# Performance work log

Measured on AMD Instinct MI355X. Metric: run time of the kernel, lower is better.

The kernel has to match this reference:

```python
import jax
import jax.numpy as jnp
from jax import lax

D_MODEL = 1024
BATCH = 2
SEQ = 8192
DEPTH = 2

GRID_W = 64
CTX_LEN = 256
N_MOD = 9
D_FF = ((8 * D_MODEL // 3 + 127) // 128) * 128
EPS = 1e-6

N_GROUPS = 4
GROUP_W = D_MODEL // N_GROUPS
MIX_W = N_GROUPS * GROUP_W

CONV_K = 31
LN_EPS = 1e-5
LRU_BLOCKS = 4
LRU_CONV_K = 4
LRU_C = 8.0
RWKV_HEAD = 64
RWKV_HEADS = GROUP_W // RWKV_HEAD
DECAY_LORA = 64
AAA_LORA = 64
GATE_LORA = 128
GN_EPS = 64e-5
QK_NOPE = 64
QK_ROPE = 32
V_HEAD = 64
MLA_HEADS = GROUP_W // V_HEAD
Q_LORA = 256
KV_LORA = 128
ROPE_BASE = 10000.0
Q_BLOCK = 128
SM_SCALE = (QK_NOPE + QK_ROPE) ** -0.5

A_COLS = 2 * GROUP_W
B_COLS = 2 * GROUP_W
C_COLS = 3 * GROUP_W + DECAY_LORA + AAA_LORA + GATE_LORA
D_COLS = Q_LORA + KV_LORA + QK_ROPE
IN_COLS = A_COLS + B_COLS + C_COLS + D_COLS
IN_SPLITS = (A_COLS, A_COLS + B_COLS, A_COLS + B_COLS + C_COLS)
RWKV_SPLITS = (GROUP_W, 2 * GROUP_W, 3 * GROUP_W, 3 * GROUP_W + DECAY_LORA,
               3 * GROUP_W + DECAY_LORA + AAA_LORA)


def rms_norm(x, gain=None):
    xf = x.astype(jnp.float32)
    y = xf * lax.rsqrt(jnp.mean(xf * xf, axis=-1, keepdims=True) + EPS)
    if gain is not None:
        y = y * gain.astype(jnp.float32)
    return y.astype(x.dtype)


def layer_norm(x, gain, bias):
    xf = x.astype(jnp.float32)
    mu = jnp.mean(xf, axis=-1, keepdims=True)
    var = jnp.mean(jnp.square(xf - mu), axis=-1, keepdims=True)
    y = (xf - mu) * lax.rsqrt(var + LN_EPS)
    return (y * gain.astype(jnp.float32) + bias.astype(jnp.float32)).astype(x.dtype)


def group_norm_heads(y, gain, bias):
    yf = y.astype(jnp.float32)
    mu = jnp.mean(yf, axis=-1, keepdims=True)
    var = jnp.mean(jnp.square(yf - mu), axis=-1, keepdims=True)
    yn = (yf - mu) * lax.rsqrt(var + GN_EPS)
    g = gain.astype(jnp.float32).reshape(RWKV_HEADS, RWKV_HEAD)
    b = bias.astype(jnp.float32).reshape(RWKV_HEADS, RWKV_HEAD)
    return (yn * g + b).astype(y.dtype)


def l2_normalize(t):
    tf = t.astype(jnp.float32)
    return (tf * lax.rsqrt(jnp.maximum(jnp.sum(tf * tf, axis=-1, keepdims=True), 1e-24))).astype(t.dtype)


def modulate(x, shift, scale):
    return rms_norm(x) * (1 + scale) + shift


def swiglu(h, w13, w2):
    gate, up = jnp.split(h @ w13, 2, axis=-1)
    return (jax.nn.silu(gate) * up) @ w2


def depthwise_conv(x, w, b, pad_left, pad_right):
    y = lax.conv_general_dilated(
        x, w[:, None, :].astype(x.dtype), window_strides=(1,),
        padding=((pad_left, pad_right),), dimension_numbers=('NWC', 'WIO', 'NWC'),
        feature_group_count=x.shape[-1])
    return y + b


def token_shift(u, mu_prev, mu_next):
    zero = jnp.zeros_like(u[:, :1])
    prev = jnp.concatenate([zero, u[:, :-1]], axis=1)
    nxt = jnp.concatenate([u[:, 1:], zero], axis=1)
    return u + mu_prev * (prev - u) + mu_next * (nxt - u)


def linear_scan(a, b, h0, reverse):
    def combine(e1, e2):
        a1, b1 = e1
        a2, b2 = e2
        return a1 * a2, a2 * b1 + b2
    a_cum, h = lax.associative_scan(combine, (a, b), reverse=reverse, axis=1)
    return h + a_cum * h0[:, None, :]


def wkv7_scan(r, decay, k, v, kk, b, s0, reverse):
    def step(s, inp):
        r_t, w_t, k_t, v_t, kk_t, b_t = inp
        sa = jnp.einsum('bhvk,bhk->bhv', s, kk_t)
        s = s * w_t[:, :, None, :] - sa[..., None] * b_t[:, :, None, :] + v_t[..., None] * k_t[:, :, None, :]
        return s, jnp.einsum('bhvk,bhk->bhv', s, r_t)
    xs = tuple(jnp.moveaxis(t, 1, 0) for t in (r, decay, k, v, kk, b))
    s_final, ys = lax.scan(step, s0, xs, reverse=reverse)
    return jnp.moveaxis(ys, 0, 1), s_final


def axial_rope_tables(t_len, dtype):
    t = jnp.arange(t_len, dtype=jnp.int32)
    rows = (t // GRID_W).astype(jnp.float32)
    cols = (t % GRID_W).astype(jnp.float32)
    n_freq = QK_ROPE // 4
    inv_freq = ROPE_BASE ** (-jnp.arange(n_freq, dtype=jnp.float32) / n_freq)
    ang = jnp.stack([rows[:, None] * inv_freq, cols[:, None] * inv_freq], axis=1)
    ang = jnp.concatenate([ang, ang], axis=-1).reshape(t_len, QK_ROPE)
    return jnp.cos(ang).astype(dtype), jnp.sin(ang).astype(dtype)


def apply_rope(x, cos, sin):
    xs = x.reshape(x.shape[:-1] + (2, 2, QK_ROPE // 4))
    rot = jnp.stack([-xs[..., 1, :], xs[..., 0, :]], axis=-2).reshape(x.shape)
    return x * cos + rot * sin


def conformer_conv(u, dw_w, dw_b, ln_g, ln_b):
    val, gate = jnp.split(u, 2, axis=-1)
    z = val * jax.nn.sigmoid(gate)
    z = depthwise_conv(z, dw_w, dw_b, CONV_K // 2, CONV_K // 2)
    return jax.nn.silu(layer_norm(z, ln_g, ln_b))


def rglru_mixer(u, uc, need_ctx_out, conv_w, conv_b, w_a, b_a, w_x, b_x, lam):
    pad_l = LRU_CONV_K // 2
    pad_r = LRU_CONV_K - 1 - pad_l

    def prepare(v):
        xb, gb = jnp.split(v, 2, axis=-1)
        return depthwise_conv(xb, conv_w, conv_b, pad_l, pad_r), gb

    def gates(xv, d):
        xh = xv.reshape(xv.shape[:-1] + (LRU_BLOCKS, GROUP_W // LRU_BLOCKS))
        r = jax.nn.sigmoid(jnp.einsum('bthi,hij->bthj', xh, w_a[d]).reshape(xv.shape) + b_a[d])
        i = jax.nn.sigmoid(jnp.einsum('bthi,hij->bthj', xh, w_x[d]).reshape(xv.shape) + b_x[d])
        log_a = -LRU_C * r * jax.nn.softplus(-lam[d])
        return jnp.exp(log_a), jnp.sqrt(-jnp.expm1(2 * log_a)) * (i * xv)

    xl, gl = prepare(u)
    xc, gc = prepare(uc)
    outs_l, outs_c = [], []
    for d, rev in ((0, False), (1, True)):
        a_c, b_c = gates(xc, d)
        h_c = linear_scan(a_c, b_c, jnp.zeros_like(xc[:, 0]), rev)
        h_final = h_c[:, 0] if rev else h_c[:, -1]
        a_l, b_l = gates(xl, d)
        outs_l.append(linear_scan(a_l, b_l, h_final, rev))
        outs_c.append(h_c)
    y_l = (outs_l[0] + outs_l[1]) * jax.nn.gelu(gl)
    y_c = (outs_c[0] + outs_c[1]) * jax.nn.gelu(gc) if need_ctx_out else None
    return y_l, y_c


def rwkv7_mixer(u, uc, need_ctx_out, mu_prev, mu_next, w0, w_up, a0, a_up, g_up,
                k_k, k_a, r_k, gn_g, gn_b):
    def heads(t):
        return t.reshape(t.shape[:-1] + (RWKV_HEADS, RWKV_HEAD))

    def prepare(v):
        v = token_shift(v, mu_prev, mu_next)
        r, k, val, wd, ad, gd = jnp.split(v, RWKV_SPLITS, axis=-1)
        return heads(r), k, heads(val), jnp.tanh(wd), ad, gd, l2_normalize(heads(k * k_k))

    def run(p, d, reverse, s0):
        r, k, v, wd, ad, _, kk = p
        decay = jnp.exp(-jnp.exp(-jax.nn.softplus(-(w0[d] + wd @ w_up[d])) - 0.5))
        a = jax.nn.sigmoid(a0[d] + ad @ a_up[d])
        k_d = heads(k * (1 + (a - 1) * k_a))
        y, s = wkv7_scan(r, heads(decay), k_d, v, kk, kk * heads(a), s0, reverse)
        bonus = jnp.sum(r * k_d * r_k, axis=-1, keepdims=True) * v
        return y, bonus, s

    def readout(p, ys, bonuses):
        g = jax.nn.sigmoid(p[5]) @ g_up
        o = group_norm_heads(ys[0] + ys[1], gn_g, gn_b) + bonuses[0] + bonuses[1]
        return o.reshape(o.shape[:-2] + (GROUP_W,)) * g

    p_l = prepare(u)
    p_c = prepare(uc)
    s0 = jnp.zeros((u.shape[0], RWKV_HEADS, RWKV_HEAD, RWKV_HEAD), u.dtype)
    ys_l, bs_l, ys_c, bs_c = [], [], [], []
    for d, rev in ((0, False), (1, True)):
        y_c, b_c, s_c = run(p_c, d, rev, s0)
        y_l, b_l, _ = run(p_l, d, rev, s_c)
        ys_l.append(y_l)
        bs_l.append(b_l)
        ys_c.append(y_c)
        bs_c.append(b_c)
    out_l = readout(p_l, ys_l, bs_l)
    out_c = readout(p_c, ys_c, bs_c) if need_ctx_out else None
    return out_l, out_c


def mla_mixer(u, uc, need_ctx_out, q_norm, w_uq, kv_norm, w_ukv, cos, sin):
    def queries(v):
        cq = v[..., :Q_LORA]
        return (rms_norm(cq, q_norm) @ w_uq).reshape(v.shape[:2] + (MLA_HEADS, QK_NOPE + QK_ROPE))

    def keys_values(v):
        ckv = v[..., Q_LORA:Q_LORA + KV_LORA]
        k_rope = v[..., Q_LORA + KV_LORA:]
        kv = (rms_norm(ckv, kv_norm) @ w_ukv).reshape(v.shape[:2] + (MLA_HEADS, QK_NOPE + V_HEAD))
        return kv[..., :QK_NOPE], kv[..., QK_NOPE:], k_rope

    def assemble_k(k_nope, k_rope):
        k_rope = jnp.broadcast_to(k_rope[:, :, None, :], k_nope.shape[:-1] + (QK_ROPE,))
        return jnp.concatenate([k_nope, k_rope], axis=-1)

    def attend(q, k, v):
        s = jnp.einsum('bqhd,bkhd->bhqk', q, k, preferred_element_type=jnp.float32) * SM_SCALE
        p = jax.nn.softmax(s, axis=-1).astype(v.dtype)
        return jnp.einsum('bhqk,bkhd->bqhd', p, v)

    q = queries(u)
    q = jnp.concatenate([q[..., :QK_NOPE],
                         apply_rope(q[..., QK_NOPE:], cos[:, None, :], sin[:, None, :])], axis=-1)
    k_nope, v, k_rope = keys_values(u)
    k = assemble_k(k_nope, apply_rope(k_rope, cos, sin))
    k_nope_c, v_c, k_rope_c = keys_values(uc)
    k_c = assemble_k(k_nope_c, k_rope_c)
    k_all = jnp.concatenate([k, k_c], axis=1)
    v_all = jnp.concatenate([v, v_c], axis=1)
    bsz, t_len = q.shape[0], q.shape[1]
    q_blocks = jnp.moveaxis(q.reshape(bsz, t_len // Q_BLOCK, Q_BLOCK, MLA_HEADS, QK_NOPE + QK_ROPE), 1, 0)
    o = lax.map(lambda qb: attend(qb, k_all, v_all), q_blocks)
    o = jnp.moveaxis(o, 0, 1).reshape(bsz, t_len, MLA_HEADS * V_HEAD)
    o_c = None
    if need_ctx_out:
        o_c = attend(queries(uc), k_c, v_c).reshape(bsz, uc.shape[1], MLA_HEADS * V_HEAD)
    return o, o_c


def setup_inputs(seed: int = 0) -> dict:
    key = jax.random.key(seed)
    keys = list(jax.random.split(key, 48))

    def nrm(shape, scale):
        return jax.random.normal(keys.pop(), shape, jnp.float32) * scale

# ... rest of the reference not shown
```

## Files before the change

kernel.hip:

```cpp
#include <hip/hip_runtime.h>
#include <hip/hip_cooperative_groups.h>
#include <cstdio>
#include <cstdint>
namespace cg = cooperative_groups;
namespace pg8 {
#define PG8_LAS __attribute__((address_space(3)))
typedef unsigned short bf16_t;
typedef short bf16x8 __attribute__((ext_vector_type(8)));
typedef float f32x4 __attribute__((ext_vector_type(4)));
typedef unsigned u32x4 __attribute__((ext_vector_type(4)));
constexpr int BM = 256, BK = 64, HALF = 128, HTB = HALF * BK * 2  , STAGE_BYTES = 8 * HTB, NXCD = 8, WGM = 8;

__host__ __device__ __forceinline__ int lds_byte(int r, int c) { const int st = (r >> 4) * 2 + (c >> 5), rr = r & 15, cc = c & 31, ob = rr * 64 + cc * 2; return st * 1024 + (ob ^ (((ob >> 9) & 1) << 5)); }
__host__ __device__ __forceinline__ void stage_rc(int b, int& R, int& C) { const int st = b / 1024, sb = b % 1024, swz = sb ^ (((sb >> 9) & 1) << 5); R = (st >> 1) * 16 + swz / 64; C = (st & 1) * 32 + (swz % 64) / 2; }
__host__ __device__ __forceinline__ int perm32(int rho) { const int n = rho >> 4, i = rho & 15; return 8 * (i >> 2) + 4 * n + (i & 3); }

struct Unit { int pm, pn; };
struct Gemm { const bf16_t* A; const bf16_t* Bt; int M, N, K; };

struct StaticOrder {
    int nM, nN, nwg, G, c;
    __host__ __device__ void init(int M, int N, int G_, int c_) { nM = M / BM; nN = N / BM; nwg = nM * nN; G = G_; c = c_; }
    __host__ __device__ bool next(int i, Unit& u) const {
        const long L = (long)i * G + c; if (L >= nwg) return false;
// ... 534 lines not shown
    const int lane = tid & 63, wave = tid >> 6, fr = lane & 15, fq = lane >> 4;
    const int bh = b * 4 + h;
    constexpr int KSTR = 104, VSTR = 72, KBUF = 64 * KSTR, VBUF = 64 * VSTR;
    bf16* Ks = (bf16*)lds;
    bf16* Vs = (bf16*)lds + 2 * KBUF;
    const int qw = q0 + wave * 32;
    bf16x8 qf[2][3];
#pragma unroll
    for (int qt = 0; qt < 2; ++qt)
#pragma unroll
        for (int ks = 0; ks < 3; ++ks) qf[qt][ks] = *(const bf16x8*)(QB + ((size_t)bh * TT + qw + qt * 16 + fr) * 96 + ks * 32 + fq * 8);
    float mrun[2] = {-1e30f, -1e30f}, lrun[2] = {0.f, 0.f};
    f32x4 o[4][2];
#pragma unroll
    for (int dt = 0; dt < 4; ++dt)
#pragma unroll
        for (int qt = 0; qt < 2; ++qt) o[dt][qt] = (f32x4){0.f, 0.f, 0.f, 0.f};
    const v4u* kg = (const v4u*)(KB + ((size_t)bh * TT + key_lo) * 96);
    const bf16* vg = VT + ((size_t)bh * 64 + (tid >> 3)) * TT + key_lo + (tid & 7) * 8;
    const int kc0 = tid, kc1 = 512 + tid;
    const int ko0 = (kc0 / 12) * KSTR + (kc0 % 12) * 8, ko1 = (kc1 / 12) * KSTR + (kc1 % 12) * 8, vo = (tid >> 3) * VSTR + (tid & 7) * 8;
    v4u rk0, rk1 = {0u, 0u, 0u, 0u}, rv;
    rk0 = kg[kc0]; if (tid < 256) rk1 = kg[kc1]; rv = *(const v4u*)vg;
    *(v4u*)(Ks + ko0) = rk0; if (tid < 256) *(v4u*)(Ks + ko1) = rk1; *(v4u*)(Vs + vo) = rv;
    __syncthreads();
    for (int kt = 0; kt < nkt; ++kt) {
        const int cur = kt & 1;
        if (kt + 1 < nkt) { const v4u* kn = kg + (size_t)(kt + 1) * 768; rk0 = kn[kc0]; if (tid < 256) rk1 = kn[kc1]; rv = *(const v4u*)(vg + (kt + 1) * 64); }
        const bf16* kb = Ks + cur * KBUF; const bf16* vb = Vs + cur * VBUF;
        f32x4 st[4][2];
#pragma unroll
        for (int k4 = 0; k4 < 4; ++k4) {
            st[k4][0] = (f32x4){0.f, 0.f, 0.f, 0.f}; st[k4][1] = st[k4][0];
#pragma unroll
            for (int ks = 0; ks < 3; ++ks) { const bf16x8 kf = *(const bf16x8*)(kb + (k4 * 16 + fr) * KSTR + ks * 32 + fq * 8);
                st[k4][0] = __builtin_amdgcn_mfma_f32_16x16x32_bf16(kf, qf[0][ks], st[k4][0], 0, 0, 0);
                st[k4][1] = __builtin_amdgcn_mfma_f32_16x16x32_bf16(kf, qf[1][ks], st[k4][1], 0, 0, 0); }
        }
        bf16x8 pb[2][2];
#pragma unroll
        for (int qt = 0; qt < 2; ++qt) {
            float mx = st[0][qt][0];
#pragma unroll
            for (int k4 = 0; k4 < 4; ++k4)
#pragma unroll
                for (int j = 0; j < 4; ++j) mx = fmaxf(mx, st[k4][qt][j]);
            mx = fmaxf(mx, __shfl_xor(mx, 16)); mx = fmaxf(mx, __shfl_xor(mx, 32));
            const float mn = fmaxf(mrun[qt], mx), alpha = __builtin_amdgcn_exp2f(mrun[qt] - mn); mrun[qt] = mn;
            float ls = 0.f;
#pragma unroll
            for (int k4 = 0; k4 < 4; ++k4)
#pragma unroll
                for (int j = 0; j < 4; ++j) { const float p = __builtin_amdgcn_exp2f(st[k4][qt][j] - mn); st[k4][qt][j] = p; ls += p; }
            lrun[qt] = lrun[qt] * alpha + ls;
#pragma unroll
            for (int dt = 0; dt < 4; ++dt) o[dt][qt] *= alpha;
#pragma unroll
            for (int u = 0; u < 2; ++u) { v4u w;
                w.x = pg8::cvt_pk_bf16(st[2 * u][qt][0], st[2 * u][qt][1]); w.y = pg8::cvt_pk_bf16(st[2 * u][qt][2], st[2 * u][qt][3]);
                w.z = pg8::cvt_pk_bf16(st[2 * u + 1][qt][0], st[2 * u + 1][qt][1]); w.w = pg8::cvt_pk_bf16(st[2 * u + 1][qt][2], st[2 * u + 1][qt][3]);
                pb[u][qt] = __builtin_bit_cast(bf16x8, w); }
        }
#pragma unroll
        for (int dt = 0; dt < 4; ++dt)
#pragma unroll
            for (int u = 0; u < 2; ++u) {
                const v2u lo = *(const v2u*)(vb + (dt * 16 + fr) * VSTR + 32 * u + 4 * fq), hi = *(const v2u*)(vb + (dt * 16 + fr) * VSTR + 32 * u + 16 + 4 * fq);
                v4u vw; vw.x = lo.x; vw.y = lo.y; vw.z = hi.x; vw.w = hi.y;
                const bf16x8 va = __builtin_bit_cast(bf16x8, vw);
                o[dt][0] = __builtin_amdgcn_mfma_f32_16x16x32_bf16(va, pb[u][0], o[dt][0], 0, 0, 0);
                o[dt][1] = __builtin_amdgcn_mfma_f32_16x16x32_bf16(va, pb[u][1], o[dt][1], 0, 0, 0);
            }
        if (kt + 1 < nkt) { const int nb = cur ^ 1; *(v4u*)(Ks + nb * KBUF + ko0) = rk0; if (tid < 256) *(v4u*)(Ks + nb * KBUF + ko1) = rk1; *(v4u*)(Vs + nb * VBUF + vo) = rv; }
        __syncthreads();
    }
#pragma unroll
    for (int qt = 0; qt < 2; ++qt) {
        float lt = lrun[qt]; lt += __shfl_xor(lt, 16); lt += __shfl_xor(lt, 32);
        const float inv = 1.f / lt;
        const int q = qw + qt * 16 + fr;
        const size_t row = q < TLEN ? (size_t)b * TLEN + q : (size_t)NLAT + b * CTXL + (q - TLEN);
#pragma unroll
        for (int dt = 0; dt < 4; ++dt) { const f32x4 v = o[dt][qt] * inv; v2u w; w.x = pk2(v[0], v[1]); w.y = pk2(v[2], v[3]);
            *(v2u*)(Y + row * DM + 768 + h * 64 + dt * 16 + fq * 4) = w; }
    }
}
__device__ __forceinline__ void lru_prefix(int bd, int tid) {
    unsigned char* ws = karg_ws();
    if (tid >= 256) return;
    const int ch = tid, b = bd >> 1, d = bd & 1;
    const float* SA = (const float*)(ws + M_SEGA); const float* SB = (const float*)(ws + M_SEGB); float* H0 = (float*)(ws + M_H0);
    const int ctile0 = 512 + b * 8, ltile0 = b * 256;
    float hst = 0.f;
#pragma unroll 8
    for (int i = 0; i < 8; ++i) { const int j = ctile0 + (d ? 7 - i : i); const size_t o = (size_t)(j * 2 + d) * 256 + ch; H0[o] = hst; hst = SA[o] * hst + SB[o]; }
#pragma unroll 16
    for (int i = 0; i < 256; ++i) { const int j = ltile0 + (d ? 255 - i : i); const size_t o = (size_t)(j * 2 + d) * 256 + ch; H0[o] = hst; hst = SA[o] * hst + SB[o]; }
}
__device__ __forceinline__ void lru_rescan(const Args& a, int l, unsigned char* lds, int tile, int tid) {
    unsigned char* ws = karg_ws();
    const int ch = tid & 255, d = tid >> 8;
    const int row0 = tile * 32;
    float hst = ((const float*)(ws + M_H0))[(size_t)(tile * 2 + d) * 256 + ch];
    const float lam = IN(22)[(l * 2 + d) * 256 + ch];
    const float cch = -8.f * log1pf(__expf(-lam));
    const bf16* LR = (const bf16*)(ws + M_LR0 + (size_t)d * A8); const bf16* LIX = (const bf16*)(ws + M_LIX0 + (size_t)d * A8);
    float* hs = (float*)lds;
#pragma unroll 16
    for (int tt = 0; tt < 32; ++tt) { const int t = d ? 31 - tt : tt; const size_t o = (size_t)(row0 + t) * 256 + ch;
        const float al = __expf(cch * bf2f(LR[o])); const float bb = sqrtf(fmaxf(1.f - al * al, 0.f)) * bf2f(LIX[o]);
        hst = al * hst + bb; hs[(d * 32 + t) * 256 + ch] = hst; }
    __syncthreads();
    const bf16* U = (const bf16*)(ws + OFF_HU); bf16* Y = (bf16*)(ws + OFF_XMY);
#pragma unroll 8
    for (int tt = 0; tt < 16; ++tt) { const int t = d * 16 + tt;
        const float y = (hs[t * 256 + ch] + hs[(32 + t) * 256 + ch]) * geluf_(bf2f(U[(size_t)(row0 + t) * UC + 768 + ch]));
        Y[(size_t)(row0 + t) * DM + 256 + ch] = (bf16)f2bf(y); }
    __syncthreads();
}
__device__ __forceinline__ void phase_m2(const Args& a, int l, unsigned char* lds, int G, int bid, int tid) {
    unsigned char* ws = karg_ws();
    const bf16* QB = (const bf16*)(ws + M_QB); const bf16* KB = (const bf16*)(ws + M_KB); const bf16* VT = (const bf16*)(ws + M_VT);
    bf16* Y = (bf16*)(ws + OFF_XMY);
    const int nunits = (l == 0) ? 264 : 256;
    for (int u = bid; u < nunits; u += G) {
        if (u < 256) attn_unit(lds, QB, KB, VT, Y, u >> 7, (u >> 5) & 3, (u & 31) * 256, 0, 132, tid);
        else attn_unit(lds, QB, KB, VT, Y, (u - 256) >> 2, (u - 256) & 3, TLEN, TLEN, 4, tid);
    }
    if (bid < 4) lru_prefix(bid, tid);
}

__device__ __forceinline__ void phase_m3(const Args& a, int l, unsigned char* lds, int G, int bid, int tid) {
    unsigned char* ws = karg_ws();
    const bf16* U = (const bf16*)(ws + OFF_HU);
    const int lane = tid & 63, ch = tid & 255, part = tid >> 8;
    const float* mup = IN(23) + l * 1024; const float* mun = IN(24) + l * 1024;
    bf16* RR = (bf16*)(ws + M_RR); bf16* KKo = (bf16*)(ws + M_KK); bf16* VV = (bf16*)(ws + M_VV); bf16* GC = (bf16*)(ws + M_GC);
    float* kl = (float*)lds;
    float* kkn = (float*)(lds + 32768);
    bf16* twb = (bf16*)(lds + 65536);
    bf16* tab = (bf16*)(lds + 70144);
    bf16* tgb = (bf16*)(lds + 74752);
    for (int tile = bid; tile < NTILE; tile += G) {
        const TileInfo ti = tile_info(tile);
        const int row0 = tile * 32;
        lru_rescan(a, l, lds, tile, ltid());
        {
            const int tid2 = ltid(); const int chunk = tid2 & 127, tg8 = tid2 >> 7, c0 = chunk * 8;
            const bf16* ub = U + (size_t)row0 * UC + 1024 + c0;
            v4u rw[10];
#pragma unroll
            for (int q = 0; q < 10; ++q) { const int tl = tg8 * 8 + q - 1; const int t = ti.t0 + tl;
                rw[q] = (t >= 0 && t < ti.seqlen) ? *(const v4u*)(ub + (ptrdiff_t)tl * UC) : (v4u){0u, 0u, 0u, 0u}; }
            const f32x4 mp0 = *(const f32x4*)(mup + c0), mp1 = *(const f32x4*)(mup + c0 + 4), mn0 = *(const f32x4*)(mun + c0), mn1 = *(const f32x4*)(mun + c0 + 4);
            const float mp[8] = {mp0[0], mp0[1], mp0[2], mp0[3], mp1[0], mp1[1], mp1[2], mp1[3]}, mn[8] = {mn0[0], mn0[1], mn0[2], mn0[3], mn1[0], mn1[1], mn1[2], mn1[3]};
#pragma unroll
            for (int q = 0; q < 8; ++q) { const int tl = tg8 * 8 + q; float ts[8];
#pragma unroll
                for (int e = 0; e < 8; ++e) { const unsigned wm = rw[q][e >> 1], w0 = rw[q + 1][e >> 1], wn = rw[q + 2][e >> 1];
                    const float um = (e & 1) ? __uint_as_float(wm & 0xffff0000u) : __uint_as_float(wm << 16);
                    const float u0 = (e & 1) ? __uint_as_float(w0 & 0xffff0000u) : __uint_as_float(w0 << 16);
                    const float un = (e & 1) ? __uint_as_float(wn & 0xffff0000u) : __uint_as_float(wn << 16);
                    ts[e] = u0 + mp[e] * (um - u0) + mn[e] * (un - u0); }
                if (chunk >= 32 && chunk < 64) { float* kp = kl + tl * 256 + (c0 - 256); *(f32x4*)kp = (f32x4){ts[0], ts[1], ts[2], ts[3]}; *(f32x4*)(kp + 4) = (f32x4){ts[4], ts[5], ts[6], ts[7]}; }
                else {
                    if (chunk >= 96 && chunk < 104) {
#pragma unroll
                        for (int e = 0; e < 8; ++e) ts[e] = tanhf_(ts[e]); }
                    if (chunk >= 112) {
#pragma unroll
                        for (int e = 0; e < 8; ++e) ts[e] = sigm(ts[e]); }
                    v4u o; o.x = pk2(ts[0], ts[1]); o.y = pk2(ts[2], ts[3]); o.z = pk2(ts[4], ts[5]); o.w = pk2(ts[6], ts[7]);
                    if (chunk < 32) *(v4u*)(RR + (size_t)(row0 + tl) * 256 + c0) = o;
                    else if (chunk < 96) *(v4u*)(VV + (size_t)(row0 + tl) * 256 + (c0 - 512)) = o;
                    else if (chunk < 104) *(v4u*)(twb + tl * 72 + (c0 - 768)) = o;
                    else if (chunk < 112) *(v4u*)(tab + tl * 72 + (c0 - 832)) = o;
                    else *(v4u*)(tgb + tl * 136 + (c0 - 896)) = o; }
            }
        }
        __syncthreads();
        {
            const int tid2 = ltid(); const int ch = tid2 & 255, pt = tid2 >> 8; const float kkc = IN(30)[l * 256 + ch];
#pragma unroll 4
            for (int q = 0; q < 16; ++q) { const int t = pt * 16 + q; const float kr = kl[t * 256 + ch] * kkc; const float nrm = wave_sum(kr * kr);
                const float kk = kr * rsqrtf(fmaxf(nrm, 1e-24f)); kkn[t * 256 + ch] = kk; KKo[(size_t)(row0 + t) * 256 + ch] = (bf16)f2bf(kk); }
        }
        __syncthreads();
        {
            const int tid2 = ltid(); const int ln = tid2 & 63, wv = __builtin_amdgcn_readfirstlane(tid2 >> 6), fr = ln & 15, fq = ln >> 4;
            const bf16* WUPt = (const bf16*)(ws + W_WUP); const bf16* AUPt = (const bf16*)(ws + W_AUP); const bf16* GUPt = (const bf16*)(ws + W_GUP);
            bf16x8 aw[2][2], aa[2][2];
#pragma unroll
            for (int mt = 0; mt < 2; ++mt)
#pragma unroll
                for (int ks = 0; ks < 2; ++ks) { aw[mt][ks] = *(const bf16x8*)(twb + (mt * 16 + fr) * 72 + ks * 32 + fq * 8); aa[mt][ks] = *(const bf16x8*)(tab + (mt * 16 + fr) * 72 + ks * 32 + fq * 8); }
#pragma unroll 1
            for (int dn = 0; dn < 4; ++dn) { const int d = dn >> 1, nt = wv * 2 + (dn & 1), ch = nt * 16 + fr;
                f32x4 cw[2], ca[2];
#pragma unroll
                for (int mt = 0; mt < 2; ++mt) { cw[mt] = (f32x4){0.f, 0.f, 0.f, 0.f}; ca[mt] = cw[mt]; }
#pragma unroll
                for (int ks = 0; ks < 2; ++ks) { const bf16x8 bw = *(const bf16x8*)(WUPt + ((size_t)d * 256 + ch) * 64 + ks * 32 + fq * 8), ba = *(const bf16x8*)(AUPt + ((size_t)d * 256 + ch) * 64 + ks * 32 + fq * 8);
#pragma unroll
                    for (int mt = 0; mt < 2; ++mt) { cw[mt] = __builtin_amdgcn_mfma_f32_16x16x32_bf16(aw[mt][ks], bw, cw[mt], 0, 0, 0); ca[mt] = __builtin_amdgcn_mfma_f32_16x16x32_bf16(aa[mt][ks], ba, ca[mt], 0, 0, 0); } }
                const float w0 = IN(25)[(l * 2 + d) * 256 + ch], a0 = IN(27)[(l * 2 + d) * 256 + ch], kac = IN(31)[l * 256 + ch];
                float* WW = (float*)(ws + M_WW) + (size_t)d * NR * 256; bf16* BB = (bf16*)(ws + M_BB + (size_t)d * A8); bf16* KD = (bf16*)(ws + M_KD + (size_t)d * A8);
#pragma unroll
                for (int mt = 0; mt < 2; ++mt)
#pragma unroll
                    for (int j = 0; j < 4; ++j) { const int t = mt * 16 + fq * 4 + j; const size_t o = (size_t)(row0 + t) * 256 + ch;
                        const float e = sigm(w0 + cw[mt][j]) * 0.6065306597126334f;
                        const float av = sigm(a0 + ca[mt][j]);
                        WW[o] = __expf(-e);
                        KD[o] = (bf16)f2bf(kl[t * 256 + ch] * (1.f + (av - 1.f) * kac));
                        BB[o] = (bf16)f2bf(kkn[t * 256 + ch] * av); }
            }
#pragma unroll 1
            for (int nl = 0; nl < 2; ++nl) { const int ch = (wv * 2 + nl) * 16 + fr;
                f32x4 cg[2] = {(f32x4){0.f, 0.f, 0.f, 0.f}, (f32x4){0.f, 0.f, 0.f, 0.f}};
#pragma unroll
                for (int ks = 0; ks < 4; ++ks) { const bf16x8 bg = *(const bf16x8*)(GUPt + (size_t)ch * 128 + ks * 32 + fq * 8);
#pragma unroll
                    for (int mt = 0; mt < 2; ++mt) { const bf16x8 ag = *(const bf16x8*)(tgb + (mt * 16 + fr) * 136 + ks * 32 + fq * 8); cg[mt] = __builtin_amdgcn_mfma_f32_16x16x32_bf16(ag, bg, cg[mt], 0, 0, 0); } }
#pragma unroll
                for (int mt = 0; mt < 2; ++mt)
#pragma unroll
                    for (int j = 0; j < 4; ++j) GC[(size_t)(row0 + mt * 16 + fq * 4 + j) * 256 + ch] = (bf16)f2bf(cg[mt][j]);
            }
        }
        __syncthreads();
    }
}

typedef const unsigned cu32;
typedef const float cf32;
__device__ __forceinline__ int chain_row(int b, int d, int tau) {
    return tau < CTXL ? (NLAT + b * CTXL + (d ? CTXL - 1 - tau : tau)) : (b * TLEN + (d ? TLEN - 1 - (tau - CTXL) : (tau - CTXL)));
}
template <int MODE>
__device__ __forceinline__ void rwkv_steps(float (&S)[64], int b, int h, int d, int tau0, int n, unsigned char* ws, int lane, float* wl) {
    const bf16* KKp = (const bf16*)(ws + M_KK); const bf16* RRp = (const bf16*)(ws + M_RR); const bf16* VVp = (const bf16*)(ws + M_VV);
    const float* WWp = (const float*)(ws + M_WW) + (size_t)d * NR * 256; const bf16* BBp = (const bf16*)(ws + M_BB + (size_t)d * A8); const bf16* KDp = (const bf16*)(ws + M_KD + (size_t)d * A8);
    float* YS = (float*)(ws + M_YS) + (size_t)d * NR * 256;
    float pk, pw, pb, pkd = 0.f, pr = 0.f, pv = 0.f; size_t poff;
#define RWKV_LOAD(s_) do { poff = (size_t)chain_row(b, d, tau0 + (s_)) * 256 + h * 64 + lane; pk = bf2f(KKp[poff]); pw = WWp[poff]; pb = bf2f(BBp[poff]); \
        if (MODE != 1) { pkd = bf2f(KDp[poff]); pv = bf2f(VVp[poff]); } if (MODE == 2) pr = bf2f(RRp[poff]); } while (0)
    RWKV_LOAD(0);
    for (int s = 0; s < n; ++s) {
        float* buf = wl + (s & 1) * 320;
        buf[lane] = pk; buf[64 + lane] = pw; buf[128 + lane] = pb;
        if (MODE != 1) buf[192 + lane] = pkd;
        if (MODE == 2) buf[256 + lane] = pr;
        const float vv = pv; const size_t yoff = poff;
        if (s + 1 < n) RWKV_LOAD(s + 1);
        float sa0 = 0.f, sa1 = 0.f, sa2 = 0.f, sa3 = 0.f;
#pragma unroll
        for (int i = 0; i < 64; i += 4) { const f32x4 k4 = *(const f32x4*)(buf + i);
            sa0 += S[i] * k4[0]; sa1 += S[i + 1] * k4[1]; sa2 += S[i + 2] * k4[2]; sa3 += S[i + 3] * k4[3]; }
        const float nsa = -((sa0 + sa1) + (sa2 + sa3));
        float y0 = 0.f, y1 = 0.f, y2 = 0.f, y3 = 0.f;
#pragma unroll
        for (int i = 0; i < 64; i += 4) { const f32x4 w4 = *(const f32x4*)(buf + 64 + i), b4 = *(const f32x4*)(buf + 128 + i);
            f32x4 t = nsa * b4;
            if (MODE != 1) { const f32x4 kd4 = *(const f32x4*)(buf + 192 + i); t += vv * kd4; }
            S[i] = S[i] * w4[0] + t[0]; S[i + 1] = S[i + 1] * w4[1] + t[1]; S[i + 2] = S[i + 2] * w4[2] + t[2]; S[i + 3] = S[i + 3] * w4[3] + t[3];
            if (MODE == 2) { const f32x4 r4 = *(const f32x4*)(buf + 256 + i); y0 += S[i] * r4[0]; y1 += S[i + 1] * r4[1]; y2 += S[i + 2] * r4[2]; y3 += S[i + 3] * r4[3]; } }
        if (MODE == 2) YS[yoff] = (y0 + y1) + (y2 + y3);
    }
#undef RWKV_LOAD
}
typedef float f32x2 __attribute__((ext_vector_type(2)));
__device__ __forceinline__ void rwkv_pass1(f32x2 (&SL)[32], f32x2 (&SI)[32], int b, int h, int d, int tau0, int n, unsigned char* ws, int lane, float* wl) {
    const bf16* KKp = (const bf16*)(ws + M_KK); const bf16* VVp = (const bf16*)(ws + M_VV); const bf16* RRp = (const bf16*)(ws + M_RR);
    const float* WWp = (const float*)(ws + M_WW) + (size_t)d * NR * 256; const bf16* BBp = (const bf16*)(ws + M_BB + (size_t)d * A8); const bf16* KDp = (const bf16*)(ws + M_KD + (size_t)d * A8);
    float* YS = (float*)(ws + M_YS) + (size_t)d * NR * 256; float* PR = (float*)(ws + M_PR) + (size_t)d * NR * 256;
    float pk, pw, pb, pkd, pv, pr; size_t poff;
#define RWKV_LOAD(s_) do { poff = (size_t)chain_row(b, d, tau0 + (s_)) * 256 + h * 64 + lane; pk = bf2f(KKp[poff]); pw = WWp[poff]; pb = bf2f(BBp[poff]); pkd = bf2f(KDp[poff]); pv = bf2f(VVp[poff]); pr = bf2f(RRp[poff]); } while (0)
    RWKV_LOAD(0);
    for (int s = 0; s < n; ++s) {
        float* buf = wl + (s & 1) * 320;
        buf[lane] = pk; buf[64 + lane] = pw; buf[128 + lane] = pb; buf[192 + lane] = pkd; buf[256 + lane] = pr;
        const float vv = pv; const size_t yoff = poff;
        if (s + 1 < n) RWKV_LOAD(s + 1);
        f32x2 aL0 = {0.f, 0.f}, aL1 = aL0, aI0 = aL0, aI1 = aL0;
#pragma unroll
        for (int q = 0; q < 16; ++q) { const f32x4 k4 = *(const f32x4*)(buf + 4 * q);
            aL0 += SL[2 * q] * k4.lo; aL1 += SL[2 * q + 1] * k4.hi; aI0 += SI[2 * q] * k4.lo; aI1 += SI[2 * q + 1] * k4.hi; }
        const f32x2 tL = aL0 + aL1, tI = aI0 + aI1;
        const float nsl = -(tL.x + tL.y), nsi = -(tI.x + tI.y);
        f32x2 yL0 = {0.f, 0.f}, yL1 = yL0, yI0 = yL0, yI1 = yL0;
#pragma unroll
        for (int q = 0; q < 16; ++q) {
            const f32x4 w4 = *(const f32x4*)(buf + 64 + 4 * q), b4 = *(const f32x4*)(buf + 128 + 4 * q), kd4 = *(const f32x4*)(buf + 192 + 4 * q), r4 = *(const f32x4*)(buf + 256 + 4 * q);
            const f32x4 tl = nsl * b4 + vv * kd4, tiv = nsi * b4;
            SL[2 * q] = SL[2 * q] * w4.lo + tl.lo; SL[2 * q + 1] = SL[2 * q + 1] * w4.hi + tl.hi;
            SI[2 * q] = SI[2 * q] * w4.lo + tiv.lo; SI[2 * q + 1] = SI[2 * q + 1] * w4.hi + tiv.hi;
            yL0 += SL[2 * q] * r4.lo; yL1 += SL[2 * q + 1] * r4.hi; yI0 += SI[2 * q] * r4.lo; yI1 += SI[2 * q + 1] * r4.hi; }
        const f32x2 yl = yL0 + yL1, yp = yI0 + yI1;
        YS[yoff] = yl.x + yl.y; PR[yoff] = yp.x + yp.y;
    }
#undef RWKV_LOAD
}
__device__ __forceinline__ void phase_m4(const Args& a, unsigned char* lds, int G, int bid, int tid) {
    const int lane = tid & 63, wave = __builtin_amdgcn_readfirstlane(tid >> 6);
    unsigned char* ws = karg_ws(); float* PL = (float*)(ws + M_PL);
    if (wave >= 4) return;
    for (int task = bid * 4 + wave; task < 16 * NSEG; task += G * 4) {
        const int seg = task & (NSEG - 1), chain = task >> 6;
        const int d = chain & 1, h = (chain >> 1) & 3, b = chain >> 3;
        f32x2 SL[32], SI[32]; int ln = lane; asm volatile("" : "+v"(ln));
#pragma unroll
        for (int i = 0; i < 32; ++i) { SL[i] = (f32x2){0.f, 0.f}; SI[i] = (f32x2){(2 * i == ln) ? 1.f : 0.f, (2 * i + 1 == ln) ? 1.f : 0.f}; }
        rwkv_pass1(SL, SI, b, h, d, seg * SEGLEN, SEGLEN, ws, lane, (float*)lds + wave * 640);
        float* o = PL + (((size_t)(chain * NSEG + seg) * 2) * 64 + lane) * 64;
#pragma unroll
        for (int i = 0; i < 32; i += 2) { *(f32x4*)(o + 2 * i) = (f32x4){SL[i].x, SL[i].y, SL[i + 1].x, SL[i + 1].y}; *(f32x4*)(o + 4096 + 2 * i) = (f32x4){SI[i].x, SI[i].y, SI[i + 1].x, SI[i + 1].y}; }
    }
}
__device__ __forceinline__ void phase_m5(const Args& a, unsigned char* lds, int G, int bid, int tid) {
    unsigned char* ws = karg_ws(); const float* PL = (const float*)(ws + M_PL); float* SI = (float*)(ws + M_SINIT);
    float* Sx = (float*)lds;
    const int lane = tid & 63, wv = __builtin_amdgcn_readfirstlane(tid >> 6), fr = lane & 15, fq = lane >> 4;
    const bool act = wv < 4;
    for (int u = bid; u < 64; u += G) {
        const int chain = u >> 2, row0 = (u & 3) * 16, col = (wv & 3) * 16 + fr;
        const float* Pg = PL + ((size_t)(chain * NSEG) * 2 + 1) * 4096; const float* Lg = PL + ((size_t)(chain * NSEG) * 2) * 4096;
        float* SIc = SI + (size_t)(chain * NSEG) * 4096;
        f32x4 cur = {0.f, 0.f, 0.f, 0.f}; f32x4 lv[3]; float pb[3][16];
#pragma unroll
        for (int q = 0; q < 3; ++q) { lv[q] = cur;
            if (act) { const float* Pn = Pg + (size_t)q * 8192; const float* Ln = Lg + (size_t)q * 8192;
#pragma unroll
                for (int ks = 0; ks < 16; ++ks) pb[q][ks] = Pn[(4 * ks + fq) * 64 + col];
#pragma unroll
                for (int j = 0; j < 4; ++j) lv[q][j] = Ln[(row0 + fq * 4 + j) * 64 + col]; } }
        for (int g0 = 0; g0 < NSEG - 1; g0 += 3) {
#pragma unroll
            for (int q = 0; q < 3; ++q) { const int g = g0 + q;
                if (act) {
#pragma unroll
                    for (int j = 0; j < 4; ++j) { SIc[(size_t)g * 4096 + (row0 + fq * 4 + j) * 64 + col] = cur[j]; Sx[(fq * 4 + j) * 68 + col] = cur[j]; }
                }
                __syncthreads();
                if (act) {
                    f32x4 acc = lv[q];
#pragma unroll
                    for (int ks = 0; ks < 16; ++ks) { const float av = Sx[fr * 68 + 4 * ks + fq]; acc = __builtin_amdgcn_mfma_f32_16x16x4f32(av, pb[q][ks], acc, 0, 0, 0); }
                    cur = acc;
                    if (g + 3 < NSEG - 1) { const float* Pn = Pg + (size_t)(g + 3) * 8192; const float* Ln = Lg + (size_t)(g + 3) * 8192;
#pragma unroll
                        for (int ks = 0; ks < 16; ++ks) pb[q][ks] = Pn[(4 * ks + fq) * 64 + col];
#pragma unroll
                        for (int j = 0; j < 4; ++j) lv[q][j] = Ln[(row0 + fq * 4 + j) * 64 + col]; }
                }
                __syncthreads();
            }
        }
        if (act) {
#pragma unroll
            for (int j = 0; j < 4; ++j) SIc[(size_t)(NSEG - 1) * 4096 + (row0 + fq * 4 + j) * 64 + col] = cur[j];
        }
    }
}
__device__ __forceinline__ void phase_m6(const Args& a, unsigned char* lds, int G, int bid, int tid) {
    const int lane = tid & 63, wave = __builtin_amdgcn_readfirstlane(tid >> 6);
    unsigned char* ws = karg_ws(); const float* SI = (const float*)(ws + M_SINIT);
    float* wl = (float*)lds + wave * 256;
    for (int task = bid * 8 + wave; task < 16 * (NSEG - 1); task += G * 8) {
        const int seg = 1 + task % (NSEG - 1), chain = task / (NSEG - 1);
        const int d = chain & 1, h = (chain >> 1) & 3, b = chain >> 3;
        float* YS = (float*)(ws + M_YS) + (size_t)d * NR * 256; const float* PR = (const float*)(ws + M_PR) + (size_t)d * NR * 256;
        f32x2 S0[32];
        const float* si = SI + ((size_t)(chain * NSEG + seg) * 64 + lane) * 64;
#pragma unroll
        for (int i = 0; i < 32; i += 2) { const f32x4 v = *(const f32x4*)(si + 2 * i); S0[i] = v.lo; S0[i + 1] = v.hi; }
        const int tau0 = seg * SEGLEN;
        size_t o0 = (size_t)chain_row(b, d, tau0) * 256 + h * 64 + lane, o1 = (size_t)chain_row(b, d, tau0 + 1) * 256 + h * 64 + lane;
        float p0 = PR[o0], p1 = PR[o1], y0 = YS[o0], y1 = YS[o1];
        for (int s = 0; s < SEGLEN; s += 2) {
            wl[lane] = p0; wl[64 + lane] = p1;
            const size_t c0 = o0, c1 = o1; const float yy0 = y0, yy1 = y1;
            if (s + 2 < SEGLEN) { o0 = (size_t)chain_row(b, d, tau0 + s + 2) * 256 + h * 64 + lane; o1 = (size_t)chain_row(b, d, tau0 + s + 3) * 256 + h * 64 + lane; p0 = PR[o0]; p1 = PR[o1]; y0 = YS[o0]; y1 = YS[o1]; }
            f32x2 a0 = {0.f, 0.f}, a1 = a0, b0 = a0, b1 = a0;
#pragma unroll
            for (int q = 0; q < 16; ++q) { const f32x4 u = *(const f32x4*)(wl + 4 * q), w = *(const f32x4*)(wl + 64 + 4 * q);
                a0 += S0[2 * q] * u.lo; a1 += S0[2 * q + 1] * u.hi; b0 += S0[2 * q] * w.lo; b1 += S0[2 * q + 1] * w.hi; }
            const f32x2 ta = a0 + a1, tb = b0 + b1;
            YS[c0] = yy0 + (ta.x + ta.y); YS[c1] = yy1 + (tb.x + tb.y);
            asm volatile("" ::: "memory");
        }
    }
}
__device__ __forceinline__ void phase_m7(const Args& a, int l, int gw, int NGW, int lane) {
    unsigned char* ws = karg_ws();
    const float* Y0 = (const float*)(ws + M_YS); const float* Y1 = Y0 + (size_t)NR * 256;
    const bf16* RR = (const bf16*)(ws + M_RR); const bf16* VV = (const bf16*)(ws + M_VV); const bf16* KD0 = (const bf16*)(ws + M_KD); const bf16* KD1 = (const bf16*)(ws + M_KD + A8);
    const bf16* GC = (const bf16*)(ws + M_GC); bf16* Y = (bf16*)(ws + OFF_XMY);
    for (int r = gw; r < NR; r += NGW) {
#pragma unroll
        for (int h = 0; h < 4; ++h) { const int c = h * 64 + lane; const size_t o = (size_t)r * 256 + c;
            const float ys = Y0[o] + Y1[o];
            const float mu = wave_sum(ys) * (1.f / 64.f); const float dv = ys - mu; const float var = wave_sum(dv * dv) * (1.f / 64.f);
            float ov = dv * rsqrtf(var + 64e-5f) * IN(33)[l * 256 + c] + IN(34)[l * 256 + c];
            const float rv = bf2f(RR[o]), rk = IN(32)[l * 256 + c], vv = bf2f(VV[o]);
            const float b0 = wave_sum(rv * bf2f(KD0[o]) * rk), b1 = wave_sum(rv * bf2f(KD1[o]) * rk);
            ov += (b0 + b1) * vv;
            Y[(size_t)r * DM + 512 + c] = (bf16)f2bf(ov * bf2f(GC[o])); }
    }
}

#define LAS __attribute__((address_space(3)))
#define XB_TMO      128
#define XB_XCNT(j)  (256  + 64 * (j))
#define XB_XSUB(j)  (1280 + 64 * (j))
#define XB_XGEN(j)  (2304 + 64 * (j))
#define XB_TOP      3328
#define XB_TOPGEN   3392
#define XCD_BAR_WORDS 3456
#define XB_SPIN_CAP (1u << 18)

__device__ __forceinline__ unsigned xb_ld(unsigned* p)              { return __hip_atomic_load(p, __ATOMIC_RELAXED, __HIP_MEMORY_SCOPE_AGENT); }
__device__ __forceinline__ unsigned xb_add(unsigned* p, unsigned v) { return __hip_atomic_fetch_add(p, v, __ATOMIC_RELAXED, __HIP_MEMORY_SCOPE_AGENT); }
__device__ __forceinline__ unsigned xb_xcc_id() { return (unsigned)__builtin_amdgcn_s_getreg((3 << 11) | 20) & 0xFu; }
#define XB_SPIN(cond, bar) do { unsigned _sp = 0; while (cond) { __builtin_amdgcn_s_sleep(1); \
    if ((++_sp & 255u) == 0u) { if (xb_ld(&(bar)[XB_TMO])) break; if (_sp > XB_SPIN_CAP) { atomicAdd(&(bar)[XB_TMO], 1u); break; } } } } while (0)

struct XcdBarrier {
    unsigned* bar; unsigned x;
    volatile LAS unsigned* st;
};

__device__ __forceinline__ XcdBarrier xcd_barrier_post(unsigned* bar, volatile LAS unsigned* st) {
    XcdBarrier b; b.bar = bar; b.x = xb_xcc_id(); b.st = st;
    if (threadIdx.x == 0) (void)xb_add(&bar[XB_XCNT(b.x)], 1u);
    return b;
}
__device__ __forceinline__ void xcd_barrier_complete(unsigned* bar, unsigned x, unsigned& nloc, unsigned& nx) {
    const unsigned G = gridDim.x * gridDim.y * gridDim.z;
    unsigned sum, cnt, mine, sp = 0u;
    for (;;) {
        sum = 0u; cnt = 0u; mine = 0u;
#pragma unroll
        for (unsigned j = 0; j < 16; ++j) { const unsigned c = xb_ld(&bar[XB_XCNT(j)]); sum += c; cnt += (c > 0u) ? 1u : 0u; mine = (j == x) ? c : mine; }
        if (sum == G) break;
        __builtin_amdgcn_s_sleep(1);
        if ((++sp & 255u) == 0u) { if (xb_ld(&bar[XB_TMO])) break; if (sp > XB_SPIN_CAP) { atomicAdd(&bar[XB_TMO], 1u); break; } }
    }
    nloc = mine > 0u ? mine : 1u; nx = cnt > 0u ? cnt : 1u;
}

__device__ __forceinline__ void xcd_barrier(const XcdBarrier& b) {
    asm volatile("s_waitcnt vmcnt(0)" ::: "memory");
    __syncthreads();
    if (threadIdx.x == 0) {
        unsigned* bar = b.bar;
        __builtin_amdgcn_s_waitcnt(0);
        unsigned nloc = b.st[0], nx = b.st[1];
        if (nloc == 0u) { xcd_barrier_complete(bar, b.x, nloc, nx); b.st[0] = nloc; b.st[1] = nx; }
        const unsigned old = xb_add(&bar[XB_XSUB(b.x)], 1u);
        const unsigned gen = old / nloc;
        if (old + 1u == (gen + 1u) * nloc) {
            __builtin_amdgcn_fence(__ATOMIC_RELEASE, "agent");
            asm volatile("s_waitcnt vmcnt(0)" ::: "memory");
            const unsigned og = xb_add(&bar[XB_TOP], 1u);
            const unsigned tg = og / nx;
            if (og + 1u == (tg + 1u) * nx) xb_add(&bar[XB_TOPGEN], 1u);
            else XB_SPIN(xb_ld(&bar[XB_TOPGEN]) == tg, bar);
            __builtin_amdgcn_fence(__ATOMIC_ACQUIRE, "agent");
            xb_add(&bar[XB_XGEN(b.x)], 1u);
            asm volatile("s_waitcnt vmcnt(0)" ::: "memory");
        } else {
            XB_SPIN(xb_ld(&bar[XB_XGEN(b.x)]) == gen, bar);
            __builtin_amdgcn_fence(__ATOMIC_ACQUIRE, "agent");
            asm volatile("s_waitcnt vmcnt(0)" ::: "memory");
        }
    }
    __syncthreads();
}

__global__ void __launch_bounds__(512, 2) mega(Args a) {
    extern __shared__ __attribute__((aligned(16))) unsigned char lds[];
    cg::grid_group grid = cg::this_grid();
    const int G = gridDim.x;
    PG8_LAS unsigned char* glds = (PG8_LAS unsigned char*)lds;
#define bid lbid()
#define tid ltid()
#define lane (ltid() & 63)
#define wave (__builtin_amdgcn_readfirstlane(ltid() >> 6))
#define gw (lbid() * 8 + __builtin_amdgcn_readfirstlane(ltid() >> 6))
#define NGW (G * 8)
    { volatile LAS unsigned* st0 = (volatile LAS unsigned*)((LAS unsigned char*)lds + 131072); if (threadIdx.x < 4) st0[threadIdx.x] = 0u; }
    __syncthreads();
    const XcdBarrier xbar = xcd_barrier_post((unsigned*)(karg_ws() + 229376), (volatile LAS unsigned*)((LAS unsigned char*)lds + 131072));
#define GSYNC() do { xcd_barrier(xbar); } while (0)

    phase_modgemv(a, (float*)lds, G, bid, tid);
    convert_weights(a, 0, (float*)(lds + 32768) + wave * (64 * 33), gw, NGW, lane, G, bid, tid);
    grid.sync();
#pragma clang loop unroll(full)
    for (int l = 0; l < 2; ++l) {
        if (l > 0) convert_weights(a, l, (float*)lds + wave * (64 * 33), gw, NGW, lane, G, bid, tid);
        phase_modulate(a, l, 0, gw, NGW, lane);
        GSYNC();
        for (int rp = 0; rp < REP_G1; ++rp)
        {
            unsigned char* ws = karg_ws(); float* outp = karg_out(); float* xctx = (float*)(ws + OFF_XCTX); bf16* XM = (bf16*)(ws + OFF_XMY); bf16* HU = (bf16*)(ws + OFF_HU); const float* modl = (const float*)(ws + OFF_MOD) + (size_t)l * 3 * 9216; (void)xctx; (void)XM; (void)HU; (void)modl; (void)outp;
            pg8::Gemm g{XM, (const bf16*)(ws + W_13A), NR, 2 * DFF, DM}; pg8::StaticOrder S; S.init(NR, 2 * DFF, G, bid);
            EpiSwiglu E{HU};
            pg8::gemm_phase<EpiSwiglu, pg8::StaticOrder, true, true>(glds, g, S, E);
        }
        GSYNC();
        {
            unsigned char* ws = karg_ws(); float* outp = karg_out(); float* xctx = (float*)(ws + OFF_XCTX); bf16* XM = (bf16*)(ws + OFF_XMY); bf16* HU = (bf16*)(ws + OFF_HU); const float* modl = (const float*)(ws + OFF_MOD) + (size_t)l * 3 * 9216; (void)xctx; (void)XM; (void)HU; (void)modl; (void)outp;
            pg8::Gemm g{HU, (const bf16*)(ws + W_2A), NR, DM, DFF}; pg8::StaticOrder S; S.init(NR, DM, G, bid);
            EpiResid E{outp, xctx, modl + 2 * 1024, 0.5f, l == 0 ? IN(0) : outp, l == 0 ? IN(2) : xctx};
            pg8::gemm_phase<EpiResid, pg8::StaticOrder, true, true>(glds, g, S, E);
        }
        GSYNC();
        phase_modulate(a, l, 1, gw, NGW, lane);
        GSYNC();
        {
            unsigned char* ws = karg_ws(); float* outp = karg_out(); float* xctx = (float*)(ws + OFF_XCTX); bf16* XM = (bf16*)(ws + OFF_XMY); bf16* HU = (bf16*)(ws + OFF_HU); const float* modl = (const float*)(ws + OFF_MOD) + (size_t)l * 3 * 9216; (void)xctx; (void)XM; (void)HU; (void)modl; (void)outp;
            pg8::Gemm g{XM, (const bf16*)(ws + W_IN), NR, UC, DM}; pg8::StaticOrder S; S.init(NR, UC, G, bid);
            EpiU E{HU, UC};
            pg8::gemm_phase<EpiU, pg8::StaticOrder, true, true>(glds, g, S, E);
        }
        GSYNC();
        for (int rp = 0; rp < REP_M1; ++rp) { phase_m1(a, l, lds, G, bid, tid);
        GSYNC(); }
        for (int rp = 0; rp < REP_M2; ++rp) { phase_m2(a, l, lds, G, bid, tid);
        GSYNC(); }
        for (int rp = 0; rp < REP_M3; ++rp) { phase_m3(a, l, lds, G, bid, tid);
        GSYNC(); }
        for (int rp = 0; rp < REP_SCAN; ++rp) { phase_m4(a, lds, G, bid, tid);
        GSYNC();
        phase_m5(a, lds, G, bid, tid);
        GSYNC();
        phase_m6(a, lds, G, bid, tid);
        GSYNC(); }
        phase_m7(a, l, gw, NGW, lane);
        GSYNC();
        {
            unsigned char* ws = karg_ws(); float* outp = karg_out(); float* xctx = (float*)(ws + OFF_XCTX); bf16* XM = (bf16*)(ws + OFF_XMY); bf16* HU = (bf16*)(ws + OFF_HU); const float* modl = (const float*)(ws + OFF_MOD) + (size_t)l * 3 * 9216; (void)xctx; (void)XM; (void)HU; (void)modl; (void)outp;
            const int MR = (l == 1) ? NLAT : NR;
            pg8::Gemm g{XM, (const bf16*)(ws + W_OUT), MR, DM, DM}; pg8::StaticOrder S; S.init(MR, DM, G, bid);
            EpiResid E{outp, xctx, modl + 5 * 1024, 1.0f, outp, xctx};
            pg8::gemm_phase<EpiResid, pg8::StaticOrder, true, true>(glds, g, S, E);
        }
        GSYNC();
        phase_modulate(a, l, 2, gw, NGW, lane);
        GSYNC();
        {
            unsigned char* ws = karg_ws(); float* outp = karg_out(); float* xctx = (float*)(ws + OFF_XCTX); bf16* XM = (bf16*)(ws + OFF_XMY); bf16* HU = (bf16*)(ws + OFF_HU); const float* modl = (const float*)(ws + OFF_MOD) + (size_t)l * 3 * 9216; (void)xctx; (void)XM; (void)HU; (void)modl; (void)outp;
            const int MR = (l == 1) ? NLAT : NR;
            pg8::Gemm g{XM, (const bf16*)(ws + W_13B), MR, 2 * DFF, DM}; pg8::StaticOrder S; S.init(MR, 2 * DFF, G, bid);
            EpiSwiglu E{HU};
            pg8::gemm_phase<EpiSwiglu, pg8::StaticOrder, true, true>(glds, g, S, E);
        }
        GSYNC();
        {
            unsigned char* ws = karg_ws(); float* outp = karg_out(); float* xctx = (float*)(ws + OFF_XCTX); bf16* XM = (bf16*)(ws + OFF_XMY); bf16* HU = (bf16*)(ws + OFF_HU); const float* modl = (const float*)(ws + OFF_MOD) + (size_t)l * 3 * 9216; (void)xctx; (void)XM; (void)HU; (void)modl; (void)outp;
            const int MR = (l == 1) ? NLAT : NR;
            pg8::Gemm g{HU, (const bf16*)(ws + W_2B), MR, DM, DFF}; pg8::StaticOrder S; S.init(MR, DM, G, bid);
            EpiResid E{outp, xctx, modl + 8 * 1024, 0.5f, outp, xctx};
            pg8::gemm_phase<EpiResid, pg8::StaticOrder, true, true>(glds, g, S, E);
        }
        GSYNC();
    }
    phase_final(a, gw, NGW, lane);
#undef bid
#undef tid
#undef lane
#undef wave
#undef gw
#undef NGW
}

extern "C" void kernel_launch(void* const* d_in, const int* in_sizes, int n_in, void* d_out, int out_size, void* d_ws, size_t ws_size, hipStream_t stream) {
    static int grid = 0;
    if (grid == 0) {
        int dev = 0, cus = 0, per_cu = 0;
        (void)hipGetDevice(&dev);
        (void)hipDeviceGetAttribute(&cus, hipDeviceAttributeMultiprocessorCount, dev);
        (void)hipFuncSetAttribute((const void*)mega, hipFuncAttributeMaxDynamicSharedMemorySize, LDS_BYTES);
        (void)hipOccupancyMaxActiveBlocksPerMultiprocessor(&per_cu, (const void*)mega, 512, LDS_BYTES);
        if (per_cu < 1) per_cu = 1;
        grid = cus * per_cu;
        if (n_in != 40 || ws_size < WS_NEED) { fprintf(stderr, "kernel_launch: unexpected n_in %d / ws %zu (need %zu)\n", n_in, ws_size, (size_t)WS_NEED); }
    }
    (void)hipMemsetAsync((char*)d_ws + OFF_MOD, 0, MOD_BYTES, stream);
    Args a{};
    for (int i = 0; i < 40; ++i) a.in[i] = (const float*)d_in[i];
    a.out = (float*)d_out; a.ws = (unsigned char*)d_ws;
    void* args[] = {&a};
    hipError_t e = hipLaunchCooperativeKernel((const void*)mega, dim3(grid), dim3(512), args, LDS_BYTES, stream);
    if (e != hipSuccess) fprintf(stderr, "cooperative launch failed: %s (grid %d)\n", hipGetErrorString(e), grid);
}
```

Before: 4.426 ms.

## Split RWKV segment scan state across two waves per chain

The RWKV pass-1 segment scan in phase_m4 previously used only 4 of 8 waves, with each wave holding the full 64-column state. Now each segment task is split across two waves, each holding half the state columns. Partial dot products are exchanged through LDS with a block barrier every timestep, and the output writes are deferred one step. This halves per-wave register state and uses all waves, but adds a __syncthreads per step and extra LDS traffic.

```diff
diff --git a/kernel.hip b/kernel.hip
--- a/kernel.hip
+++ b/kernel.hip
@@ -860,19 +860,64 @@
 #undef RWKV_LOAD
 }
 __device__ __forceinline__ void phase_m4(const Args& a, unsigned char* lds, int G, int bid, int tid) {
-    const int lane = tid & 63, wave = __builtin_amdgcn_readfirstlane(tid >> 6);
+    const int lane = tid & 63, wave = __builtin_amdgcn_readfirstlane(tid >> 6), half = wave >> 2, tk = wave & 3;
     unsigned char* ws = karg_ws(); float* PL = (float*)(ws + M_PL);
-    if (wave >= 4) return;
-    for (int task = bid * 4 + wave; task < 16 * NSEG; task += G * 4) {
-        const int seg = task & (NSEG - 1), chain = task >> 6;
+    float* wl = (float*)lds + wave * 320;
+    float* xch = (float*)lds + 8 * 320 + tk * 1024;
+    float* ych = xch + 512;
+    const bf16* KKp = (const bf16*)(ws + M_KK); const bf16* VVp = (const bf16*)(ws + M_VV); const bf16* RRp = (const bf16*)(ws + M_RR);
+    for (int task0 = bid * 4; task0 < 16 * NSEG; task0 += G * 4) {
+        const int task = task0 + tk; const int seg = task & (NSEG - 1), chain = task >> 6;
         const int d = chain & 1, h = (chain >> 1) & 3, b = chain >> 3;
-        f32x2 SL[32], SI[32]; int ln = lane; asm volatile("" : "+v"(ln));
-#pragma unroll
-        for (int i = 0; i < 32; ++i) { SL[i] = (f32x2){0.f, 0.f}; SI[i] = (f32x2){(2 * i == ln) ? 1.f : 0.f, (2 * i + 1 == ln) ? 1.f : 0.f}; }
-        rwkv_pass1(SL, SI, b, h, d, seg * SEGLEN, SEGLEN, ws, lane, (float*)lds + wave * 640);
-        float* o = PL + (((size_t)(chain * NSEG + seg) * 2) * 64 + lane) * 64;
-#pragma unroll
-        for (int i = 0; i < 32; i += 2) { *(f32x4*)(o + 2 * i) = (f32x4){SL[i].x, SL[i].y, SL[i + 1].x, SL[i + 1].y}; *(f32x4*)(o + 4096 + 2 * i) = (f32x4){SI[i].x, SI[i].y, SI[i + 1].x, SI[i + 1].y}; }
+        const float* WWp = (const float*)(ws + M_WW) + (size_t)d * NR * 256; const bf16* BBp = (const bf16*)(ws + M_BB + (size_t)d * A8); const bf16* KDp = (const bf16*)(ws + M_KD + (size_t)d * A8);
+        float* YS = (float*)(ws + M_YS) + (size_t)d * NR * 256; float* PR = (float*)(ws + M_PR) + (size_t)d * NR * 256;
+        f32x2 SL[16], SI[16]; int ln = lane; asm volatile("" : "+v"(ln));
+#pragma unroll
+        for (int i = 0; i < 16; ++i) { SL[i] = (f32x2){0.f, 0.f}; SI[i] = (f32x2){(32 * half + 2 * i == ln) ? 1.f : 0.f, (32 * half + 2 * i + 1 == ln) ? 1.f : 0.f}; }
+        const int tau0 = seg * SEGLEN, cidx = h * 64 + 32 * half + (lane & 31);
+        float p0, p1, p2, pv; size_t rowoff, prevoff = 0;
+#define M4_LOAD(s_) do { rowoff = (size_t)chain_row(b, d, tau0 + (s_)) * 256; const size_t po = rowoff + cidx; \
+            if (lane < 32) { p0 = bf2f(KKp[po]); p1 = WWp[po]; p2 = bf2f(BBp[po]); } else { p0 = bf2f(KDp[po]); p1 = bf2f(RRp[po]); p2 = 0.f; } pv = bf2f(VVp[rowoff + h * 64 + lane]); } while (0)
+        M4_LOAD(0);
+        for (int s = 0; s < SEGLEN; ++s) {
+            float* buf = wl + (s & 1) * 160; const int l31 = lane & 31;
+            if (lane < 32) { buf[l31] = p0; buf[32 + l31] = p1; buf[64 + l31] = p2; } else { buf[96 + l31] = p0; buf[128 + l31] = p1; }
+            const float vv = pv; const size_t yoff = rowoff + h * 64 + lane;
+            if (s + 1 < SEGLEN) M4_LOAD(s + 1);
+            f32x2 aL0 = {0.f, 0.f}, aL1 = aL0, aI0 = aL0, aI1 = aL0;
+#pragma unroll
+            for (int q = 0; q < 8; ++q) { const f32x4 k4 = *(const f32x4*)(buf + 4 * q);
+                aL0 += SL[2 * q] * k4.lo; aL1 += SL[2 * q + 1] * k4.hi; aI0 += SI[2 * q] * k4.lo; aI1 += SI[2 * q + 1] * k4.hi; }
+            const f32x2 tL = aL0 + aL1, tI = aI0 + aI1;
+            float* xw = xch + (s & 1) * 256;
+            xw[half * 128 + lane] = tL.x + tL.y; xw[half * 128 + 64 + lane] = tI.x + tI.y;
+            __syncthreads();
+            const float nsl = -(xw[lane] + xw[128 + lane]), nsi = -(xw[64 + lane] + xw[192 + lane]);
+            if (s > 0) {
+                const float* yr = ych + ((s - 1) & 1) * 256;
+                if (half == 0) YS[prevoff] = yr[lane] + yr[128 + lane]; else PR[prevoff] = yr[64 + lane] + yr[192 + lane];
+            }
+            f32x2 yL0 = {0.f, 0.f}, yL1 = yL0, yI0 = yL0, yI1 = yL0;
+#pragma unroll
+            for (int q = 0; q < 8; ++q) {
+                const f32x4 w4 = *(const f32x4*)(buf + 32 + 4 * q), b4 = *(const f32x4*)(buf + 64 + 4 * q), kd4 = *(const f32x4*)(buf + 96 + 4 * q), r4 = *(const f32x4*)(buf + 128 + 4 * q);
+                const f32x4 tl = nsl * b4 + vv * kd4, tiv = nsi * b4;
+                SL[2 * q] = SL[2 * q] * w4.lo + tl.lo; SL[2 * q + 1] = SL[2 * q + 1] * w4.hi + tl.hi;
+                SI[2 * q] = SI[2 * q] * w4.lo + tiv.lo; SI[2 * q + 1] = SI[2 * q + 1] * w4.hi + tiv.hi;
+                yL0 += SL[2 * q] * r4.lo; yL1 += SL[2 * q + 1] * r4.hi; yI0 += SI[2 * q] * r4.lo; yI1 += SI[2 * q + 1] * r4.hi; }
+            const f32x2 yl = yL0 + yL1, yp = yI0 + yI1;
+            float* yw = ych + (s & 1) * 256;
+            yw[half * 128 + lane] = yl.x + yl.y; yw[half * 128 + 64 + lane] = yp.x + yp.y;
+            prevoff = yoff;
+        }
+#undef M4_LOAD
+        __syncthreads();
+        { const float* yr = ych + ((SEGLEN - 1) & 1) * 256;
+          if (half == 0) YS[prevoff] = yr[lane] + yr[128 + lane]; else PR[prevoff] = yr[64 + lane] + yr[192 + lane]; }
+        float* o = PL + (((size_t)(chain * NSEG + seg) * 2) * 64 + lane) * 64 + 32 * half;
+#pragma unroll
+        for (int i = 0; i < 16; i += 2) { *(f32x4*)(o + 2 * i) = (f32x4){SL[i].x, SL[i].y, SL[i + 1].x, SL[i + 1].y}; *(f32x4*)(o + 4096 + 2 * i) = (f32x4){SI[i].x, SI[i].y, SI[i + 1].x, SI[i + 1].y}; }
+        __syncthreads();
     }
 }
 __device__ __forceinline__ void phase_m5(const Args& a, unsigned char* lds, int G, int bid, int tid) {
```

Result: faster. 4.307 ms (-2.7%).
